# Kernel tuning notes

Hardware: AMD Instinct MI355X
Metric: run time of the kernel (lower is better)

## Reference

```python
"""Hybrid diffusion / flow-matching backbone: one inference step serving two request groups with shared weights.

Each trunk layer (DEPTH of them) is a sandwich-normalised, adaLN-modulated pair of sub-layers:
  1. token-mixing sub-layer with parallel head groups (Hymba-style): one combined input projection whose
     columns are split between
       - mixer A: short gated convolution (LFM2 style), y = B * conv3(C * x), centred width-3 depthwise conv,
       - mixer B: bidirectional RG-LRU (Griffin): per direction a width-4 directional depthwise conv, block-diagonal
         recurrence / input gates, h_t = a_t h_{t-1} + sqrt(1 - a_t^2) (i_t x_t), a_t = sigmoid(L)^(8 r_t);
         the two directions are summed and multiplied by a GeLU gate branch,
     outputs concatenated over head groups into one output projection;
  2. channel mixer: gated MLP with a centred width-3 depthwise conv between up-projection and activation.
Context tokens are modulated by the learned vector c_ctx, latent tokens by the per-request vector c.
Context tokens read only context tokens; the latent RG-LRU scans start from the final context scan state of
their own direction; convolutions treat context and latent as separate sequences.
Latent tokens form a grid with GRID_W columns; on odd layers the token-mixing sub-layer of the latent stream runs
in column-major grid order (rows = L // GRID_W), on even layers in row-major order.

Inputs:
  x_prompt (BATCH, SEQ, D_MODEL)           context tokens of new requests
  x_sample (DEC_BATCH, DEC_SEQ, D_MODEL)   noisy latent tokens at one denoising step
  state_h  (DEC_BATCH, DEPTH, 2, D_RNN)    cached final context RG-LRU states [forward, backward] per layer
  c        (DEC_BATCH, D_MODEL)            conditioning vectors of the denoising requests
  c_ctx    (D_MODEL,)                      learned context modulation vector
  then the stacked per-layer weights.
Output tuple:
  y_prompt    (BATCH, SEQ, D_MODEL)
  y_sample    (DEC_BATCH, DEC_SEQ, D_MODEL)
  new_state_h (BATCH, DEPTH, 2, D_RNN)     final context RG-LRU states of group (i), layout of state_h
"""
import jax, jax.numpy as jnp
from jax import lax

D_MODEL = 2048
BATCH = 16
SEQ = 256
DEPTH = 4
DEC_BATCH = 8
DEC_SEQ = 4096

GRID_W = 64
D_MIX = D_MODEL
D_CONV = D_MIX // 2
D_RNN = D_MIX - D_CONV
N_RNN_HEADS = 16
RNN_HEAD_DIM = D_RNN // N_RNN_HEADS
CONV_A_W = 3
RNN_CONV_W = 4
FFN_CONV_W = 3
D_FF = 3 * D_MODEL
RGLRU_C = 8.0
D_IN = 3 * D_CONV + 2 * D_RNN
N_MOD = 6
EPS = 1e-6


def rmsnorm(x, g):
    xf = x.astype(jnp.float32)
    var = jnp.mean(xf * xf, axis=-1, keepdims=True)
    return (xf * lax.rsqrt(var + EPS) * g.astype(jnp.float32)).astype(x.dtype)


def centred_dwconv(x, w):
    k = w.shape[0]
    p = k // 2
    length = x.shape[1]
    xp = jnp.pad(x, ((0, 0), (p, p), (0, 0)))
    return sum(xp[:, i:i + length] * w[i] for i in range(k))


def directional_dwconv(x, w, b):
    k = w.shape[0]
    length = x.shape[1]
    xp = jnp.pad(x, ((0, 0), (k - 1, 0), (0, 0)))
    return sum(xp[:, i:i + length] * w[i] for i in range(k)) + b


def _linear_combine(left, right):
    a1, b1 = left
    a2, b2 = right
    return a1 * a2, a2 * b1 + b2


def rglru_direction(x, conv_w, conv_b, w_a, b_a, w_x, b_x, lam, h0):
    bsz, length, _ = x.shape
    xc = directional_dwconv(x, conv_w, conv_b)
    xh = xc.reshape(bsz, length, N_RNN_HEADS, RNN_HEAD_DIM)
    r = jax.nn.sigmoid(jnp.einsum("blhi,hij->blhj", xh, w_a).reshape(bsz, length, D_RNN) + b_a)
    i = jax.nn.sigmoid(jnp.einsum("blhi,hij->blhj", xh, w_x).reshape(bsz, length, D_RNN) + b_x)
    log_a = -RGLRU_C * r.astype(jnp.float32) * jax.nn.softplus(-lam.astype(jnp.float32))
    a = jnp.exp(log_a)
    v = jnp.sqrt(-jnp.expm1(2.0 * log_a)) * (i * xc).astype(jnp.float32)
    a_cum, h_from_zero = lax.associative_scan(_linear_combine, (a, v), axis=1)
    h = h_from_zero + a_cum * h0.astype(jnp.float32)[:, None, :]
    return h.astype(x.dtype), h[:, -1].astype(x.dtype)


def token_mixers(u, h0, w_in, conv_a_w, rnn_conv_w, rnn_conv_b, rnn_w_a, rnn_b_a,
                 rnn_w_x, rnn_b_x, rnn_lam, w_out):
    proj = u @ w_in
    bg, cg, xa, xr, gr = jnp.split(
        proj, [D_CONV, 2 * D_CONV, 3 * D_CONV, 3 * D_CONV + D_RNN], axis=-1)
    y_a = bg * centred_dwconv(cg * xa, conv_a_w)
    h_f, last_f = rglru_direction(xr, rnn_conv_w[0], rnn_conv_b[0], rnn_w_a[0], rnn_b_a[0],
                                  rnn_w_x[0], rnn_b_x[0], rnn_lam[0], h0[:, 0])
    h_b, last_b = rglru_direction(xr[:, ::-1], rnn_conv_w[1], rnn_conv_b[1], rnn_w_a[1], rnn_b_a[1],
                                  rnn_w_x[1], rnn_b_x[1], rnn_lam[1], h0[:, 1])
    y_b = (h_f + h_b[:, ::-1]) * jax.nn.gelu(gr)
    y = jnp.concatenate([y_a, y_b], axis=-1) @ w_out
    return y, jnp.stack([last_f, last_b], axis=1)


def conv_ffn(u, w_up, conv_w, w_down):
    h = centred_dwconv(u @ w_up, conv_w)
    g, v = jnp.split(h, 2, axis=-1)
    return (jax.nn.gelu(g) * v) @ w_down


def to_col_major(x, rows):
    b, length, d = x.shape
    return x.reshape(b, rows, GRID_W, d).transpose(0, 2, 1, 3).reshape(b, length, d)


def to_row_major(x, rows):
    b, length, d = x.shape
    return x.reshape(b, GRID_W, rows, d).transpose(0, 2, 1, 3).reshape(b, length, d)


def trunk_layer(x, mod, h0, col_rows, norm_g, w_in, conv_a_w, rnn_conv_w, rnn_conv_b,
                rnn_w_a, rnn_b_a, rnn_w_x, rnn_b_x, rnn_lam, w_out, ffn_up, ffn_conv_w, ffn_down):
    sh1, sc1, g1, sh2, sc2, g2 = jnp.split(mod, N_MOD, axis=-1)
    u = rmsnorm(x, norm_g[0]) * (1.0 + sc1) + sh1
    if col_rows is not None:
        u = to_col_major(u, col_rows)
    y, h_last = token_mixers(u, h0, w_in, conv_a_w, rnn_conv_w, rnn_conv_b, rnn_w_a, rnn_b_a,
                             rnn_w_x, rnn_b_x, rnn_lam, w_out)
    if col_rows is not None:
        y = to_row_major(y, col_rows)
    x = x + g1 * rmsnorm(y, norm_g[1])
    u = rmsnorm(x, norm_g[2]) * (1.0 + sc2) + sh2
    x = x + g2 * rmsnorm(conv_ffn(u, ffn_up, ffn_conv_w, ffn_down), norm_g[3])
    return x, h_last


def setup_inputs(seed: int = 0) -> dict:
    key = jax.random.key(seed)
    ks = jax.random.split(key, 24)
    f32 = jnp.float32
    nrm = lambda k, shape, s: jax.random.normal(k, shape, f32) * s
    a0 = jax.random.uniform(ks[16], (DEPTH, 2, D_RNN), f32, 0.9, 0.999)
    return {
        "x_prompt": nrm(ks[0], (BATCH, SEQ, D_MODEL), 1.0),
        "x_sample": nrm(ks[1], (DEC_BATCH, DEC_SEQ, D_MODEL), 1.0),
        "state_h": nrm(ks[2], (DEC_BATCH, DEPTH, 2, D_RNN), 0.5),
        "c": nrm(ks[3], (DEC_BATCH, D_MODEL), 1.0),
        "c_ctx": nrm(ks[4], (D_MODEL,), 1.0),
        "w_ada": nrm(ks[5], (DEPTH, D_MODEL, N_MOD * D_MODEL), 0.5 * D_MODEL ** -0.5),
        "b_ada": nrm(ks[6], (DEPTH, N_MOD * D_MODEL), 0.01),
        "norm_g": 1.0 + nrm(ks[7], (DEPTH, 4, D_MODEL), 0.05),
        "w_in": nrm(ks[8], (DEPTH, D_MODEL, D_IN), D_MODEL ** -0.5),
        "conv_a_w": nrm(ks[9], (DEPTH, CONV_A_W, D_CONV), CONV_A_W ** -0.5),
        "rnn_conv_w": nrm(ks[10], (DEPTH, 2, RNN_CONV_W, D_RNN), RNN_CONV_W ** -0.5),
        "rnn_conv_b": nrm(ks[11], (DEPTH, 2, D_RNN), 0.01),
        "rnn_w_a": nrm(ks[12], (DEPTH, 2, N_RNN_HEADS, RNN_HEAD_DIM, RNN_HEAD_DIM), RNN_HEAD_DIM ** -0.5),
        "rnn_b_a": nrm(ks[13], (DEPTH, 2, D_RNN), 0.01),
        "rnn_w_x": nrm(ks[14], (DEPTH, 2, N_RNN_HEADS, RNN_HEAD_DIM, RNN_HEAD_DIM), RNN_HEAD_DIM ** -0.5),
        "rnn_b_x": nrm(ks[15], (DEPTH, 2, D_RNN), 0.01),
        "rnn_lam": jnp.log(a0) - jnp.log1p(-a0),
        "w_out": nrm(ks[17], (DEPTH, D_MIX, D_MODEL), D_MIX ** -0.5),
        "ffn_up": nrm(ks[18], (DEPTH, D_MODEL, 2 * D_FF), D_MODEL ** -0.5),
        "ffn_conv_w": nrm(ks[19], (DEPTH, FFN_CONV_W, 2 * D_FF), FFN_CONV_W ** -0.5),
        "ffn_down": nrm(ks[20], (DEPTH, D_FF, D_MODEL), D_FF ** -0.5),
    }


def reference(x_prompt, x_sample, state_h, c, c_ctx, w_ada, b_ada, norm_g, w_in, conv_a_w,
              rnn_conv_w, rnn_conv_b, rnn_w_a, rnn_b_a, rnn_w_x, rnn_b_x, rnn_lam, w_out,
              ffn_up, ffn_conv_w, ffn_down):
    rows = x_sample.shape[1] // GRID_W
    h_zero = jnp.zeros((x_prompt.shape[0], 2, D_RNN), x_prompt.dtype)
    xp, xs = x_prompt, x_sample
    ctx_states = []
    for l in range(DEPTH):
        lw = (norm_g[l], w_in[l], conv_a_w[l], rnn_conv_w[l], rnn_conv_b[l], rnn_w_a[l], rnn_b_a[l],
              rnn_w_x[l], rnn_b_x[l], rnn_lam[l], w_out[l], ffn_up[l], ffn_conv_w[l], ffn_down[l])
        mod_ctx = (jax.nn.silu(c_ctx) @ w_ada[l] + b_ada[l])[None, None, :]
        mod_lat = (jax.nn.silu(c) @ w_ada[l] + b_ada[l])[:, None, :]
        xp, h_ctx = trunk_layer(xp, mod_ctx, h_zero, None, *lw)
        ctx_states.append(h_ctx)
        xs, _ = trunk_layer(xs, mod_lat, state_h[:, l], rows if l % 2 == 1 else None, *lw)
    new_state_h = jnp.stack(ctx_states, axis=1)
    return (xp, xs, new_state_h)
```

## Files before the change

kernel.hip:

```cpp
#include <hip/hip_runtime.h>
#include <cstdio>
#include <cstdint>

#ifndef PROBE_DUP
#define PROBE_DUP 0
#endif
#ifndef MK_SINGLE
#define MK_SINGLE 1
#endif

namespace pg8 {
#define PG8_LAS __attribute__((address_space(3)))
typedef unsigned short bf16_t;
typedef short bf16x8 __attribute__((ext_vector_type(8)));
typedef float f32x4 __attribute__((ext_vector_type(4)));
typedef unsigned u32x4 __attribute__((ext_vector_type(4)));
constexpr int BM = 256, BK = 64, HALF = 128, HTB = HALF * BK * 2, STAGE_BYTES = 8 * HTB, NXCD = 8, WGM = 8;

__host__ __device__ __forceinline__ int lds_byte(int r, int c) { const int st = (r >> 4) * 2 + (c >> 5), rr = r & 15, cc = c & 31, ob = rr * 64 + cc * 2; return st * 1024 + (ob ^ (((ob >> 9) & 1) << 5)); }
__host__ __device__ __forceinline__ void stage_rc(int b, int& R, int& C) { const int st = b / 1024, sb = b % 1024, swz = sb ^ (((sb >> 9) & 1) << 5); R = (st >> 1) * 16 + swz / 64; C = (st & 1) * 32 + (swz % 64) / 2; }
__host__ __device__ __forceinline__ int perm32(int rho) { const int n = rho >> 4, i = rho & 15; return 8 * (i >> 2) + 4 * n + (i & 3); }

struct Unit { int pm, pn; };
struct Gemm { const bf16_t* A; const bf16_t* Bt; int M, N, K; };

struct StaticOrder {
    int nM, nN, nwg, G, c;
    __host__ __device__ void init(int M, int N, int G_, int c_) { nM = M / BM; nN = N / BM; nwg = nM * nN; G = G_; c = c_; }
    __host__ __device__ bool next(int i, Unit& u) const {
        const long L = (long)i * G + c; if (L >= nwg) return false;
        int wgid = (int)L; { const int q = nwg / NXCD, r = nwg % NXCD, xcd = wgid % NXCD, off = wgid / NXCD; wgid = (xcd < r ? xcd * (q + 1) : r * (q + 1) + (xcd - r) * q) + off; }
        const int nig = WGM * nN, gid = wgid / nig, fm = gid * WGM, gsz = (nM - fm) < WGM ? (nM - fm) : WGM;
        u.pm = fm + ((wgid % nig) % gsz); u.pn = (wgid % nig) / gsz; return true;
    }
    __device__ __forceinline__ void a_ready(const Unit&) const {}
    __device__ __forceinline__ void done(const Unit&) const {}
};

__device__ __forceinline__ unsigned cvt_pk_bf16(float lo, float hi) { unsigned r; asm volatile("v_cvt_pk_bf16_f32 %0, %1, %2" : "=v"(r) : "v"(lo), "v"(hi)); return r; }

struct EpiBf16Store {
    static constexpr bool PERM = true, AFTER_DRAIN = false;
    bf16_t* O; int ldc;
    __device__ __forceinline__ void operator()(const f32x4 (&acc)[2][2][4][2], const Unit& u, int wr, int wc, int fr, int fq, PG8_LAS unsigned char*) const {
        const int row0 = u.pm * BM + wr * 64 + fr, col0 = u.pn * BM + wc * 32 + 8 * fq;
#pragma unroll
        for (int ai = 0; ai < 2; ++ai)
#pragma unroll
            for (int m = 0; m < 4; ++m) { bf16_t* rowp = O + (size_t)(row0 + ai * HALF + m * 16) * ldc + col0;
#pragma unroll
                for (int bj = 0; bj < 2; ++bj) { const f32x4 v0 = acc[ai][bj][m][0], v1 = acc[ai][bj][m][1];
                    u32x4 w; w.x = cvt_pk_bf16(v0[0], v0[1]); w.y = cvt_pk_bf16(v0[2], v0[3]); w.z = cvt_pk_bf16(v1[0], v1[1]); w.w = cvt_pk_bf16(v1[2], v1[3]);
                    *(u32x4*)(rowp + bj * HALF) = w; } }
    }
};
struct EpiF32Store {
    static constexpr bool PERM = false, AFTER_DRAIN = false;
    float* C; int ldc;
    __device__ __forceinline__ void operator()(const f32x4 (&acc)[2][2][4][2], const Unit& u, int wr, int wc, int fr, int fq, PG8_LAS unsigned char*) const {
        const int row0 = u.pm * BM + wr * 64 + fr, col0 = u.pn * BM + wc * 32 + 4 * fq;
#pragma unroll
        for (int ai = 0; ai < 2; ++ai)
#pragma unroll
            for (int m = 0; m < 4; ++m) { float* rowp = C + (size_t)(row0 + ai * HALF + m * 16) * ldc + col0;
#pragma unroll
                for (int bj = 0; bj < 2; ++bj)
#pragma unroll
                    for (int n = 0; n < 2; ++n) *(f32x4*)(rowp + bj * HALF + n * 16) = acc[ai][bj][m][n]; }
    }
};

template <class Epi, class Sched, bool ALIGN_EPI = false, bool SP2 = false>
__device__ __forceinline__ void gemm_phase(PG8_LAS unsigned char* lds, PG8_LAS unsigned char* xlds, const Gemm g, const Sched& S, const Epi& E) {
    int tid = threadIdx.x; asm volatile("" : "+v"(tid));
    const int wid = __builtin_amdgcn_readfirstlane(tid >> 6), lane = tid & 63, wr = wid >> 2, wc = wid & 3, fr = lane & 15, fq = lane >> 4;
    const int K = g.K, nt = K / BK;
    unsigned voffA[2], voffB[2];
#pragma unroll
    for (int i = 0; i < 2; ++i) { int R, C; stage_rc(tid * 16 + i * 8192, R, C); const int Rb = Epi::PERM ? ((R & ~31) + perm32(R & 31)) : R;
        voffA[i] = (unsigned)(R * K + C) * 2u; voffB[i] = (unsigned)(Rb * K + C) * 2u; }
    const size_t kstep = (size_t)(BK * 2);
    const size_t hstep = (size_t)HALF * K * 2;
    const size_t tstep = 2 * hstep;
    const unsigned ldsw = (unsigned)wid * 1024u;
    const int aoff = lds_byte(wr * 64 + fr, fq * 8), boff = lds_byte(wc * 32 + fr, fq * 8);
#define PG8_SA(b, h) (((b) * 2 + (h)) * HTB)
#define PG8_SB(b, h) ((4 + (b) * 2 + (h)) * HTB)
#define PG8_STAGE(bufoff, gbase, voff) do { _Pragma("unroll") for (int _i = 0; _i < 2; ++_i) \
        __builtin_amdgcn_global_load_lds((const unsigned*)((const char*)(gbase) + (voff)[_i]), (PG8_LAS unsigned*)(lds + (bufoff) + ldsw + _i * 8192), 16, 0, 0); } while (0)
#define PG8_LDA(dst, b, h) do { _Pragma("unroll") for (int m = 0; m < 4; ++m) _Pragma("unroll") for (int k = 0; k < 2; ++k) dst[m][k] = *(const PG8_LAS bf16x8*)(lds + PG8_SA(b, h) + aoff + m * 2048 + k * 1024); } while (0)
#define PG8_LDB(dst, b, h) do { _Pragma("unroll") for (int n = 0; n < 2; ++n) _Pragma("unroll") for (int k = 0; k < 2; ++k) dst[n][k] = *(const PG8_LAS bf16x8*)(lds + PG8_SB(b, h) + boff + n * 2048 + k * 1024); } while (0)
#define PG8_MMA(ai, bj, At, Bt) do { __builtin_amdgcn_s_setprio(1); _Pragma("unroll") for (int m = 0; m < 4; ++m) _Pragma("unroll") for (int n = 0; n < 2; ++n) _Pragma("unroll") for (int k = 0; k < 2; ++k) \
        acc[ai][bj][m][n] = __builtin_amdgcn_mfma_f32_16x16x32_bf16(Bt[n][k], At[m][k], acc[ai][bj][m][n], 0, 0, 0); __builtin_amdgcn_s_setprio(0); } while (0)
#define PG8_WAIT_V(n) asm volatile("s_waitcnt vmcnt(" #n ")" ::: "memory")
#define PG8_WAIT_L(n) asm volatile("s_waitcnt lgkmcnt(" #n ")" ::: "memory")
#define PG8_BAR __builtin_amdgcn_s_barrier()
#define PG8_SCHED __builtin_amdgcn_sched_barrier(0)
    Unit cur, nxt; int ui = 0;
    if (!S.next(0, cur)) return;
    f32x4 acc[2][2][4][2];
#pragma unroll
    for (int a = 0; a < 2; ++a)
#pragma unroll
        for (int b = 0; b < 2; ++b)
#pragma unroll
            for (int m = 0; m < 4; ++m)
#pragma unroll
                for (int n = 0; n < 2; ++n) acc[a][b][m][n] = (f32x4){0.f, 0.f, 0.f, 0.f};
    bf16x8 At[4][2], B0[2][2], B1[2][2];
    const char* cA = (const char*)g.A + (size_t)cur.pm * tstep; const char* cB = (const char*)g.Bt + (size_t)cur.pn * tstep;
    S.a_ready(cur);
    if constexpr (SP2) {
        PG8_STAGE(PG8_SB(0, 0), cB, voffB); PG8_STAGE(PG8_SB(0, 1), cB + hstep, voffB); PG8_STAGE(PG8_SA(0, 0), cA, voffA); PG8_STAGE(PG8_SA(0, 1), cA + hstep, voffA);
        if (wr == 1) PG8_BAR;
        PG8_WAIT_V(2); PG8_BAR;
        PG8_STAGE(PG8_SB(1, 0), cB + kstep, voffB); PG8_STAGE(PG8_SA(1, 0), cA + kstep, voffA); PG8_STAGE(PG8_SB(1, 1), cB + hstep + kstep, voffB);
        PG8_WAIT_V(6); PG8_BAR;
    } else {
        PG8_STAGE(PG8_SB(0, 0), cB, voffB); PG8_STAGE(PG8_SA(0, 0), cA, voffA); PG8_STAGE(PG8_SB(0, 1), cB + hstep, voffB); PG8_STAGE(PG8_SA(0, 1), cA + hstep, voffA);
        if (wr == 1) PG8_BAR;
        PG8_WAIT_V(4); PG8_BAR;
        PG8_STAGE(PG8_SB(1, 0), cB + kstep, voffB); PG8_STAGE(PG8_SA(1, 0), cA + kstep, voffA); PG8_STAGE(PG8_SB(1, 1), cB + hstep + kstep, voffB);
        PG8_WAIT_V(6); PG8_BAR;
    }
    for (;;) {
        const bool has_next = S.next(ui + 1, nxt);
        const char* nA = has_next ? (const char*)g.A + (size_t)nxt.pm * tstep : cA; const char* nB = has_next ? (const char*)g.Bt + (size_t)nxt.pn * tstep : cB;
        for (int t = 0; t < nt; t += 2) {
            const bool last = (t == nt - 2);
            const char* a1 = cA + (size_t)(t + 1) * kstep;
            const char* a2 = last ? nA : cA + (size_t)(t + 2) * kstep; const char* b2 = last ? nB : cB + (size_t)(t + 2) * kstep;
            const char* a3 = a2 + kstep; const char* b3 = b2 + kstep;
            if (last && has_next) S.a_ready(nxt);
            if constexpr (SP2) {
            PG8_LDB(B0, 0, 0); PG8_LDB(B1, 0, 1); PG8_SCHED; PG8_LDA(At, 0, 0); PG8_STAGE(PG8_SA(1, 1), a1 + hstep, voffA);
            PG8_WAIT_V(8); PG8_WAIT_L(0); PG8_BAR; PG8_MMA(0, 0, At, B0); PG8_MMA(0, 1, At, B1); PG8_BAR; PG8_SCHED;
            PG8_LDA(At, 0, 1); PG8_STAGE(PG8_SB(0, 0), b2, voffB); PG8_STAGE(PG8_SB(0, 1), b2 + hstep, voffB); PG8_STAGE(PG8_SA(0, 0), a2, voffA);
            PG8_WAIT_V(8); PG8_WAIT_L(0); PG8_BAR; PG8_MMA(1, 0, At, B0); PG8_MMA(1, 1, At, B1); PG8_BAR; PG8_SCHED;
            PG8_LDB(B0, 1, 0); PG8_LDB(B1, 1, 1); PG8_SCHED; PG8_LDA(At, 1, 0); PG8_STAGE(PG8_SA(0, 1), a2 + hstep, voffA);
            PG8_WAIT_V(8); PG8_WAIT_L(0); PG8_BAR; PG8_MMA(0, 0, At, B0); PG8_MMA(0, 1, At, B1); PG8_BAR; PG8_SCHED;
            PG8_LDA(At, 1, 1); PG8_STAGE(PG8_SB(1, 0), b3, voffB); PG8_STAGE(PG8_SB(1, 1), b3 + hstep, voffB); PG8_STAGE(PG8_SA(1, 0), a3, voffA);
            PG8_WAIT_V(8); PG8_WAIT_L(0); PG8_BAR; PG8_MMA(1, 0, At, B0); PG8_MMA(1, 1, At, B1); PG8_BAR; PG8_SCHED;
            } else {
            PG8_LDB(B0, 0, 0); PG8_SCHED; PG8_LDA(At, 0, 0); PG8_STAGE(PG8_SA(1, 1), a1 + hstep, voffA);
            PG8_WAIT_L(8); PG8_BAR; PG8_WAIT_L(0); PG8_MMA(0, 0, At, B0); PG8_BAR; PG8_SCHED;
            PG8_LDB(B1, 0, 1); PG8_STAGE(PG8_SB(0, 0), b2, voffB);
            PG8_BAR; PG8_WAIT_L(0); PG8_MMA(0, 1, At, B1); PG8_BAR;
            PG8_LDA(At, 0, 1); PG8_STAGE(PG8_SA(0, 0), a2, voffA);
            PG8_BAR; PG8_WAIT_L(0); PG8_MMA(1, 0, At, B0); PG8_BAR; PG8_SCHED;
            PG8_STAGE(PG8_SB(0, 1), b2 + hstep, voffB);
            PG8_WAIT_V(6); PG8_BAR; PG8_MMA(1, 1, At, B1); PG8_BAR;
            PG8_LDB(B0, 1, 0); PG8_SCHED; PG8_LDA(At, 1, 0); PG8_STAGE(PG8_SA(0, 1), a2 + hstep, voffA);
            PG8_WAIT_L(8); PG8_BAR; PG8_WAIT_L(0); PG8_MMA(0, 0, At, B0); PG8_BAR; PG8_SCHED;
            PG8_LDB(B1, 1, 1); PG8_STAGE(PG8_SB(1, 0), b3, voffB);
            PG8_BAR; PG8_WAIT_L(0); PG8_MMA(0, 1, At, B1); PG8_BAR;
            PG8_LDA(At, 1, 1); PG8_STAGE(PG8_SA(1, 0), a3, voffA);
            PG8_BAR; PG8_WAIT_L(0); PG8_MMA(1, 0, At, B0); PG8_BAR; PG8_SCHED;
            PG8_STAGE(PG8_SB(1, 1), b3 + hstep, voffB);
            PG8_WAIT_V(6); PG8_BAR; PG8_MMA(1, 1, At, B1); PG8_BAR;
            }
        }
        if constexpr (ALIGN_EPI) { if (wr == 0) PG8_BAR; }
        if constexpr (!Epi::AFTER_DRAIN) { E(acc, cur, wr, wc, fr, fq, xlds); S.done(cur); }
        if (!has_next) break;
#pragma unroll
        for (int a = 0; a < 2; ++a)
#pragma unroll
            for (int b = 0; b < 2; ++b)
#pragma unroll
                for (int m = 0; m < 4; ++m)
#pragma unroll
                    for (int n = 0; n < 2; ++n) acc[a][b][m][n] = (f32x4){0.f, 0.f, 0.f, 0.f};
        cur = nxt; cA = nA; cB = nB; ++ui;
        if constexpr (ALIGN_EPI) { if (wr == 1) PG8_BAR; }
    }
    PG8_WAIT_V(0);
    if constexpr (!ALIGN_EPI) { if (wr == 0) PG8_BAR; }
    PG8_BAR;
#undef PG8_SA
#undef PG8_SB
#undef PG8_STAGE
#undef PG8_LDA
#undef PG8_LDB
#undef PG8_MMA
#undef PG8_WAIT_V
#undef PG8_WAIT_L
#undef PG8_BAR
#undef PG8_SCHED
}
}

constexpr int NWAVES = 8;
constexpr int D = 2048, DEPTH = 4;
constexpr int NB_CTX = 16, L_CTX = 256, NB_LAT = 8, L_LAT = 4096;
constexpr int M_CTX = NB_CTX * L_CTX, M_LAT = NB_LAT * L_LAT, M = M_CTX + M_LAT;
constexpr int DCONV = 1024, DRNN = 1024, NH = 16, HD = 64, DIN = 5120, DFF = 6144, NUP = 12288;
constexpr int NVEC = 9;
constexpr int NMODC = 6 * D;
constexpr float EPS = 1e-6f;
constexpr int NCHUNK = M / 64;

constexpr size_t MiB = 1u << 20;
constexpr size_t WS_CTL = 0, CTL_ZERO_BYTES = 64 * 1024;
constexpr size_t WS_MODV = 1 * MiB;
constexpr size_t WS_SUMM = 3 * MiB;
constexpr size_t WS_GATEW = 13 * MiB;
constexpr size_t WS_W = 48 * MiB;
constexpr size_t W_LAYER = 100 * MiB, W_IN_OFF = 0, W_OUT_OFF = 20 * MiB, W_UP_OFF = 28 * MiB, W_DOWN_OFF = 76 * MiB;
constexpr size_t WS_A = 448 * MiB;
constexpr size_t WS_BIG = 592 * MiB;
constexpr size_t WS_Y = 1024 * MiB;
constexpr size_t WS_HPRE = 1312 * MiB;
constexpr size_t WS_END = 1408 * MiB;
constexpr int CW_BAR = 1024;

constexpr int RING_BYTES = 131072;
constexpr int MISC_OFF = 155648;
constexpr int LDS_BYTES = 156160;

#define GAS __attribute__((address_space(1)))
#define LAS __attribute__((address_space(3)))
typedef unsigned short bf16;
typedef unsigned v4u __attribute__((ext_vector_type(4)));
typedef unsigned v2u __attribute__((ext_vector_type(2)));
typedef float f32x4 __attribute__((ext_vector_type(4)));
typedef float f32x2 __attribute__((ext_vector_type(2)));
#define LDS_WAIT() asm volatile("s_waitcnt lgkmcnt(0)" ::: "memory")
__device__ __forceinline__ unsigned f2bf(float f) { unsigned u = __builtin_bit_cast(unsigned, f); return (u + 0x7fffu + ((u >> 16) & 1u)) >> 16; }
__device__ __forceinline__ unsigned pk2(float lo, float hi) { return f2bf(lo) | (f2bf(hi) << 16); }
__device__ __forceinline__ float bf2f(unsigned short b) { return __builtin_bit_cast(float, ((unsigned)b) << 16); }
__device__ __forceinline__ float bflo(unsigned w) { return __builtin_bit_cast(float, w << 16); }
__device__ __forceinline__ float bfhi(unsigned w) { return __builtin_bit_cast(float, w & 0xffff0000u); }
__device__ __forceinline__ float sigmoidf_(float x) { return 1.f / (1.f + __expf(-x)); }
__device__ __forceinline__ float gelu_tanh(float x) { const float u = 1.5957691216057308f * (x + 0.044715f * x * x * x); return x / (1.f + __expf(-u)); }
__device__ __forceinline__ float wave_sum(float v) {
#pragma unroll
    for (int o = 1; o < 64; o <<= 1) v += __shfl_xor(v, o);
    return v;
}

#define XB_TMO      128
#define XB_XCNT(j)  (256  + 64 * (j))
#define XB_XSUB(j)  (1280 + 64 * (j))
#define XB_XGEN(j)  (2304 + 64 * (j))
#define XB_TOP      3328
#define XB_TOPGEN   3392
#define XCD_BAR_WORDS 3456
#define XB_SPIN_CAP (1u << 18)
__device__ __forceinline__ unsigned xb_ld(unsigned* p)              { return __hip_atomic_load(p, __ATOMIC_RELAXED, __HIP_MEMORY_SCOPE_AGENT); }
__device__ __forceinline__ unsigned xb_add(unsigned* p, unsigned v) { return __hip_atomic_fetch_add(p, v, __ATOMIC_RELAXED, __HIP_MEMORY_SCOPE_AGENT); }
__device__ __forceinline__ unsigned xb_xcc_id() { return (unsigned)__builtin_amdgcn_s_getreg((3 << 11) | 20) & 0xFu; }
#define XB_SPIN(cond, bar) do { unsigned _sp = 0; while (cond) { __builtin_amdgcn_s_sleep(1); \
    if ((++_sp & 255u) == 0u) { if (xb_ld(&(bar)[XB_TMO])) break; if (_sp > XB_SPIN_CAP) { atomicAdd(&(bar)[XB_TMO], 1u); break; } } } } while (0)
struct XcdBarrier { unsigned* bar; unsigned x; volatile LAS unsigned* st; };
__device__ __forceinline__ XcdBarrier xcd_barrier_post(unsigned* bar, volatile LAS unsigned* st) {
    XcdBarrier b; b.bar = bar; b.x = xb_xcc_id(); b.st = st;
    if (threadIdx.x == 0) (void)xb_add(&bar[XB_XCNT(b.x)], 1u);
    return b;
}
__device__ __forceinline__ void xcd_barrier_complete(unsigned* bar, unsigned x, unsigned& nloc, unsigned& nx) {
    const unsigned G = gridDim.x * gridDim.y * gridDim.z;
    unsigned sum, cnt, mine, sp = 0u;
    for (;;) {
        sum = 0u; cnt = 0u; mine = 0u;
#pragma unroll
        for (unsigned j = 0; j < 16; ++j) { const unsigned c = xb_ld(&bar[XB_XCNT(j)]); sum += c; cnt += (c > 0u) ? 1u : 0u; mine = (j == x) ? c : mine; }
        if (sum == G) break;
        __builtin_amdgcn_s_sleep(1);
        if ((++sp & 255u) == 0u) { if (xb_ld(&bar[XB_TMO])) break; if (sp > XB_SPIN_CAP) { atomicAdd(&bar[XB_TMO], 1u); break; } }
    }
    nloc = mine > 0u ? mine : 1u; nx = cnt > 0u ? cnt : 1u;
}
__device__ __forceinline__ void xcd_barrier(const XcdBarrier& b) {
    asm volatile("s_waitcnt vmcnt(0)" ::: "memory");
    __syncthreads();
    if (threadIdx.x == 0) {
        unsigned* bar = b.bar;
        __builtin_amdgcn_s_waitcnt(0);
        unsigned nloc = b.st[0], nx = b.st[1];
        if (nloc == 0u) { xcd_barrier_complete(bar, b.x, nloc, nx); b.st[0] = nloc; b.st[1] = nx; }
        const unsigned old = xb_add(&bar[XB_XSUB(b.x)], 1u);
        const unsigned gen = old / nloc;
        if (old + 1u == (gen + 1u) * nloc) {
            __builtin_amdgcn_fence(__ATOMIC_RELEASE, "agent");
            asm volatile("s_waitcnt vmcnt(0)" ::: "memory");
            const unsigned og = xb_add(&bar[XB_TOP], 1u);
            const unsigned tg = og / nx;
            if (og + 1u == (tg + 1u) * nx) xb_add(&bar[XB_TOPGEN], 1u);
            else XB_SPIN(xb_ld(&bar[XB_TOPGEN]) == tg, bar);
            __builtin_amdgcn_fence(__ATOMIC_ACQUIRE, "agent");
            xb_add(&bar[XB_XGEN(b.x)], 1u);
            asm volatile("s_waitcnt vmcnt(0)" ::: "memory");
        } else {
            XB_SPIN(xb_ld(&bar[XB_XGEN(b.x)]) == gen, bar);
            __builtin_amdgcn_fence(__ATOMIC_ACQUIRE, "agent");
            asm volatile("s_waitcnt vmcnt(0)" ::: "memory");
        }
    }
    __syncthreads();
}

struct Args {
    const float* in[21];
    float* out; unsigned char* ws;
    int ph_lo, ph_hi;
    int rep[6];
};
enum { I_XP = 0, I_XS, I_STATE, I_C, I_CCTX, I_WADA, I_BADA, I_NORMG, I_WIN, I_CONVA, I_RCW, I_RCB, I_RWA, I_RBA, I_RWX, I_RBX, I_RLAM, I_WOUT, I_FUP, I_FCW, I_FDOWN };

__device__ __forceinline__ void transpose_item(const float* W, int K, int N, bf16* WT, int k0, int n0, int dst_row0, LAS float* scr, int lane) {
#pragma unroll 8
    for (int i = 0; i < 32; ++i) { const int kk = 2 * i + (lane >> 5); scr[kk * 33 + (lane & 31)] = W[(size_t)(k0 + kk) * N + n0 + (lane & 31)]; }
    LDS_WAIT(); asm volatile("" ::: "memory");
    const int c = lane & 7;
#pragma unroll
    for (int j = 0; j < 4; ++j) { const int n = (lane >> 3) + 8 * j; const LAS float* s = scr + (8 * c) * 33 + n;
        v4u o; o.x = pk2(s[0 * 33], s[1 * 33]); o.y = pk2(s[2 * 33], s[3 * 33]); o.z = pk2(s[4 * 33], s[5 * 33]); o.w = pk2(s[6 * 33], s[7 * 33]);
        *(GAS v4u*)(WT + (size_t)(dst_row0 + n) * K + k0 + 8 * c) = o; }
    LDS_WAIT(); asm volatile("" ::: "memory");
}
constexpr int TI_IN = (D / 64) * (DIN / 32), TI_OUT = (D / 64) * (D / 32), TI_UP = (D / 64) * (NUP / 32), TI_DOWN = (DFF / 64) * (D / 32);
constexpr int TI_LAYER = TI_IN + TI_OUT + TI_UP + TI_DOWN;

__device__ __forceinline__ void pre_transposes(const Args& a, LAS unsigned char* lds, int gw, int NGW, int wave, int lane) {
    LAS float* scr = (LAS float*)(lds + wave * 16384);
    for (int it = gw; it < DEPTH * 2 * 2 * NH * 2; it += NGW) {
        const int half = it & 1, mat = it >> 1, hd = mat & 15, gate = (mat >> 4) & 1, ld = mat >> 5;
        const float* W = (gate ? a.in[I_RWX] : a.in[I_RWA]) + (size_t)(ld * NH + hd) * 64 * 64;
        transpose_item(W, 64, 64, (bf16*)(a.ws + WS_GATEW) + (size_t)((ld * 2 + gate) * NH + hd) * 64 * 64, 0, 32 * half, 32 * half, scr, lane);
    }
    for (int it = gw; it < DEPTH * TI_LAYER; it += NGW) {
        const int l = it / TI_LAYER; int r = it % TI_LAYER;
        bf16* wl = (bf16*)(a.ws + WS_W + (size_t)l * W_LAYER);
        if (r < TI_IN) { const int nblk = DIN / 32, kb = r / nblk, nb = r % nblk;
            transpose_item(a.in[I_WIN] + (size_t)l * D * DIN, D, DIN, (bf16*)((unsigned char*)wl + W_IN_OFF), 64 * kb, 32 * nb, 32 * nb, scr, lane); continue; }
        r -= TI_IN;
        if (r < TI_OUT) { const int nblk = D / 32, kb = r / nblk, nb = r % nblk;
            transpose_item(a.in[I_WOUT] + (size_t)l * D * D, D, D, (bf16*)((unsigned char*)wl + W_OUT_OFF), 64 * kb, 32 * nb, 32 * nb, scr, lane); continue; }
        r -= TI_OUT;
        if (r < TI_UP) { const int nblk = NUP / 32, kb = r / nblk, nb = r % nblk; const int n0 = 32 * nb;
            const int dst = (n0 < DFF) ? ((n0 >> 7) * 256 + (n0 & 127)) : ((((n0 - DFF) >> 7) * 256) + 128 + ((n0 - DFF) & 127));
            transpose_item(a.in[I_FUP] + (size_t)l * D * NUP, D, NUP, (bf16*)((unsigned char*)wl + W_UP_OFF), 64 * kb, n0, dst, scr, lane); continue; }
        r -= TI_UP;
        { const int nblk = D / 32, kb = r / nblk, nb = r % nblk;
            transpose_item(a.in[I_FDOWN] + (size_t)l * DFF * D, DFF, D, (bf16*)((unsigned char*)wl + W_DOWN_OFF), 64 * kb, 32 * nb, 32 * nb, scr, lane); }
    }
}

__device__ __forceinline__ void pre_mod(const Args& a, LAS unsigned char* lds, int tid, int wave, int lane) {
    LAS float* s = (LAS float*)lds;
    LAS float* red = s + NVEC * D;
    for (int i = tid; i < NVEC * D; i += NWAVES * 64) { const int v = i / D, k = i % D; const float c = (v == 0) ? a.in[I_CCTX][k] : a.in[I_C][(v - 1) * D + k]; s[i] = c / (1.f + __expf(-c)); }
    __syncthreads();
    float* modv = (float*)(a.ws + WS_MODV);
    const int cl = tid & 15, ks = tid >> 4;
    for (int item = blockIdx.x; item < DEPTH * (NMODC / 64); item += gridDim.x) {
        const int l = item / (NMODC / 64), n0 = (item % (NMODC / 64)) * 64;
        float acc[NVEC][4];
#pragma unroll
        for (int v = 0; v < NVEC; ++v) { acc[v][0] = 0.f; acc[v][1] = 0.f; acc[v][2] = 0.f; acc[v][3] = 0.f; }
// ... 249 lines not shown
                const int off = t * XROW + (cb * 32 + r) * 2;
                const float g = bf2f(*(const LAS unsigned short*)(xt + off));
                LAS unsigned short* p = (LAS unsigned short*)(hft + off);
                *p = (unsigned short)f2bf(bf2f(*p) * gelu_tanh(g));
            }
    bf16* ymix = (bf16*)(a.ws + WS_A) + DCONV + h * 64;
    const int sub = lane & 7, rsel = lane >> 3;
#pragma unroll
    for (int r0 = 0; r0 < 64; r0 += 8) {
        const int rr = r0 + rsel;
        const v4u val = *(const LAS v4u*)(hft + rr * XROW + sub * 16);
        *(v4u*)(ymix + (size_t)tok_of(q, q.s0 + rr) * D + sub * 8) = val;
    }
}

__device__ __forceinline__ void mixa_item(const Args& a, int layer, int item, int lane) {
    const int g4 = item & 3, c = item >> 2, ch0 = g4 * 256 + lane * 4;
    const SeqInfo q = seq_info(c, layer);
    const bf16* proj = (const bf16*)(a.ws + WS_BIG);
    bf16* ymix = (bf16*)(a.ws + WS_A);
    const f32x4 w0 = *(const f32x4*)(a.in[I_CONVA] + (size_t)(layer * 3 + 0) * DCONV + ch0);
    const f32x4 w1 = *(const f32x4*)(a.in[I_CONVA] + (size_t)(layer * 3 + 1) * DCONV + ch0);
    const f32x4 w2 = *(const f32x4*)(a.in[I_CONVA] + (size_t)(layer * 3 + 2) * DCONV + ch0);
    auto cx_at = [&](int s) -> f32x4 {
        if (s < 0 || s >= q.L) return (f32x4){0.f, 0.f, 0.f, 0.f};
        const bf16* row = proj + (size_t)tok_of(q, s) * DIN + ch0;
        const v2u cg = *(const v2u*)(row + DCONV), xa = *(const v2u*)(row + 2 * DCONV);
        return (f32x4){bflo(cg.x) * bflo(xa.x), bfhi(cg.x) * bfhi(xa.x), bflo(cg.y) * bflo(xa.y), bfhi(cg.y) * bfhi(xa.y)};
    };
    f32x4 cm = cx_at(q.s0 - 1), cc = cx_at(q.s0);
    for (int blk = 0; blk < 8; ++blk) {
        f32x4 cn[8]; v2u bg[8];
#pragma unroll
        for (int e = 0; e < 8; ++e) { const int s = q.s0 + 8 * blk + e; cn[e] = cx_at(s + 1); bg[e] = *(const v2u*)(proj + (size_t)tok_of(q, s) * DIN + ch0); }
#pragma unroll
        for (int e = 0; e < 8; ++e) {
            const int s = q.s0 + 8 * blk + e;
            const f32x4 hv = w0 * cm + w1 * cc + w2 * cn[e];
            const f32x4 bv = (f32x4){bflo(bg[e].x), bfhi(bg[e].x), bflo(bg[e].y), bfhi(bg[e].y)};
            const f32x4 o = bv * hv;
            v2u ov; ov.x = pk2(o.x, o.y); ov.y = pk2(o.z, o.w);
            *(v2u*)(ymix + (size_t)tok_of(q, s) * D + ch0) = ov;
            cm = cc; cc = cn[e];
        }
    }
}

__device__ __forceinline__ void convgate_item(const Args& a, int layer, int chunk, int item, int lane) {
    const int cgp = item % 12, rb = item / 12, r0 = rb * 8, ch0 = cgp * 512 + lane * 8;
    const int seqlen = (chunk == 0) ? L_CTX : L_LAT;
    const bf16* hp = (const bf16*)(a.ws + WS_HPRE) + (size_t)((ch0 >> 7) * 256 + (ch0 & 127));
    bf16* act = (bf16*)(a.ws + WS_BIG) + (size_t)(chunk * 4096) * DFF + ch0;
    const float* cw = a.in[I_FCW] + (size_t)layer * 3 * NUP;
    float wg[3][8], wv[3][8];
#pragma unroll
    for (int t = 0; t < 3; ++t)
#pragma unroll
        for (int e = 0; e < 8; ++e) { wg[t][e] = cw[t * NUP + ch0 + e]; wv[t][e] = cw[t * NUP + DFF + ch0 + e]; }
    v4u rg[10], rv[10];
#pragma unroll
    for (int i = 0; i < 10; ++i) {
        const int r = r0 - 1 + i;
        const bool ok = (i == 0) ? ((r0 % seqlen) != 0) : (i == 9) ? (((r0 + 8) % seqlen) != 0) : true;
        if (ok) { rg[i] = *(const v4u*)(hp + (size_t)r * NUP); rv[i] = *(const v4u*)(hp + (size_t)r * NUP + 128); }
        else { rg[i] = (v4u){0u, 0u, 0u, 0u}; rv[i] = (v4u){0u, 0u, 0u, 0u}; }
    }
#pragma unroll
    for (int i = 1; i <= 8; ++i) {
        float o[8];
#pragma unroll
        for (int e2 = 0; e2 < 4; ++e2) {
            const unsigned gm = rg[i - 1][e2], gc = rg[i][e2], gn = rg[i + 1][e2], vm = rv[i - 1][e2], vc = rv[i][e2], vn = rv[i + 1][e2];
            const float hg0 = wg[0][2 * e2] * bflo(gm) + wg[1][2 * e2] * bflo(gc) + wg[2][2 * e2] * bflo(gn);
            const float hg1 = wg[0][2 * e2 + 1] * bfhi(gm) + wg[1][2 * e2 + 1] * bfhi(gc) + wg[2][2 * e2 + 1] * bfhi(gn);
            const float hv0 = wv[0][2 * e2] * bflo(vm) + wv[1][2 * e2] * bflo(vc) + wv[2][2 * e2] * bflo(vn);
            const float hv1 = wv[0][2 * e2 + 1] * bfhi(vm) + wv[1][2 * e2 + 1] * bfhi(vc) + wv[2][2 * e2 + 1] * bfhi(vn);
            o[2 * e2] = gelu_tanh(hg0) * hv0; o[2 * e2 + 1] = gelu_tanh(hg1) * hv1;
        }
        v4u ov; ov.x = pk2(o[0], o[1]); ov.y = pk2(o[2], o[3]); ov.z = pk2(o[4], o[5]); ov.w = pk2(o[6], o[7]);
        *(v4u*)(act + (size_t)(r0 + i - 1) * DFF) = ov;
    }
}

constexpr int PH_PRE = 0, PH_NORM0 = 1, PH_LAYER0 = 2, NPL = 25, N_PHASES = PH_LAYER0 + DEPTH * NPL;

__global__ void __launch_bounds__(NWAVES * 64, 2) fwd_kernel(Args args) {
    extern __shared__ __attribute__((aligned(16))) unsigned char lds_raw[];
    LAS unsigned char* lds = (LAS unsigned char*)lds_raw;
    volatile LAS unsigned* MISC = (volatile LAS unsigned*)(lds + MISC_OFF);
    const int G = gridDim.x, NGW = G * NWAVES;
    const int lo = args.ph_lo, hi = args.ph_hi;
#define PHASE_IDS int tid = threadIdx.x; asm volatile("" : "+v"(tid)); const int lane = tid & 63, wave = __builtin_amdgcn_readfirstlane(tid >> 6), gw = blockIdx.x * NWAVES + wave; (void)lane; (void)gw;
    if (threadIdx.x < 32) MISC[threadIdx.x] = 0u;
    __syncthreads();
    XcdBarrier bar; bar.bar = (unsigned*)(args.ws + WS_CTL) + CW_BAR; bar.x = 0; bar.st = nullptr;
    if (hi - lo > 1) bar = xcd_barrier_post((unsigned*)(args.ws + WS_CTL) + CW_BAR, MISC + 8);
#define IN(k) (lo <= (k) && (k) < hi)
#define SEAM(k) do { if (IN(k) && IN((k) + 1)) xcd_barrier(bar); } while (0)
    unsigned char* ws = args.ws;

    if (IN(PH_PRE)) { for (int rep = 0; rep < args.rep[4]; ++rep) { PHASE_IDS pre_transposes(args, lds, gw, NGW, wave, lane); __syncthreads(); pre_mod(args, lds, tid, wave, lane); __syncthreads(); } }
    SEAM(PH_PRE);
    if (IN(PH_NORM0)) { PHASE_IDS resnorm_rows<false, true>(args, gw, NGW, lane, args.in[I_XP], args.in[I_XS], nullptr, 0, 0, 0); }
    SEAM(PH_NORM0);

    for (int l = 0; l < DEPTH; ++l) {
        const int pb = PH_LAYER0 + l * NPL;
        const bf16* wl = (const bf16*)(ws + WS_W + (size_t)l * W_LAYER);
        if (IN(pb + 0)) for (int rep = 0; rep < args.rep[0]; ++rep) {
            pg8::Gemm g{(const bf16*)(ws + WS_A), (const bf16*)((const unsigned char*)wl + W_IN_OFF), M, DIN, D}; pg8::StaticOrder S; S.init(M, DIN, G, (int)blockIdx.x);
            pg8::EpiBf16Store E{(bf16*)(ws + WS_BIG), DIN};
            pg8::gemm_phase<pg8::EpiBf16Store, pg8::StaticOrder, true, true>(lds, lds + RING_BYTES, g, S, E);
        }
        SEAM(pb + 0);
        if (IN(pb + 1)) for (int rep = 0; rep < args.rep[1]; ++rep) { PHASE_IDS LAS unsigned char* xt = lds + wave * WAVE_LDS; for (int it = gw; it < NCHUNK * NH * 2; it += NGW) scan_summary_item(args, l, it, lane, xt); }
        SEAM(pb + 1);
        if (IN(pb + 2)) for (int rep = 0; rep < args.rep[2]; ++rep) {
            PHASE_IDS
            LAS unsigned char* xt = lds + wave * WAVE_LDS;
            for (int it = gw; it < NCHUNK * NH + NCHUNK * 4; it += NGW) { if (it < NCHUNK * NH) mixb_item(args, l, it, lane, xt); else mixa_item(args, l, it - NCHUNK * NH, lane); }
        }
        SEAM(pb + 2);
        if (IN(pb + 3)) for (int rep = 0; rep < args.rep[0]; ++rep) {
            pg8::Gemm g{(const bf16*)(ws + WS_A), (const bf16*)((const unsigned char*)wl + W_OUT_OFF), M, D, D}; pg8::StaticOrder S; S.init(M, D, G, (int)blockIdx.x);
            pg8::EpiF32Store E{(float*)(ws + WS_Y), D};
            pg8::gemm_phase<pg8::EpiF32Store, pg8::StaticOrder, true, true>(lds, lds + RING_BYTES, g, S, E);
        }
        SEAM(pb + 3);
        if (IN(pb + 4)) { PHASE_IDS resnorm_rows<true, true>(args, gw, NGW, lane, args.out, args.out + (size_t)M_CTX * D, (const float*)(ws + WS_Y), l, 2, l); }
        SEAM(pb + 4);
        for (int k = 0; k < 9; ++k) {
            if (IN(pb + 5 + 2 * k)) for (int rep = 0; rep < args.rep[0]; ++rep) {
                pg8::Gemm g{(const bf16*)(ws + WS_A) + (size_t)k * 4096 * D, (const bf16*)((const unsigned char*)wl + W_UP_OFF), 4096, NUP, D}; pg8::StaticOrder S; S.init(4096, NUP, G, (int)blockIdx.x);
                pg8::EpiBf16Store E{(bf16*)(ws + WS_HPRE), NUP};
                pg8::gemm_phase<pg8::EpiBf16Store, pg8::StaticOrder, true, true>(lds, lds + RING_BYTES, g, S, E);
            }
            SEAM(pb + 5 + 2 * k);
            if (IN(pb + 6 + 2 * k)) for (int rep = 0; rep < args.rep[3]; ++rep) { PHASE_IDS for (int it = gw; it < 512 * 12; it += NGW) convgate_item(args, l, k, it, lane); }
            SEAM(pb + 6 + 2 * k);
        }
        if (IN(pb + 23)) for (int rep = 0; rep < args.rep[0]; ++rep) {
            pg8::Gemm g{(const bf16*)(ws + WS_BIG), (const bf16*)((const unsigned char*)wl + W_DOWN_OFF), M, D, DFF}; pg8::StaticOrder S; S.init(M, D, G, (int)blockIdx.x);
            pg8::EpiF32Store E{(float*)(ws + WS_Y), D};
            pg8::gemm_phase<pg8::EpiF32Store, pg8::StaticOrder, true, true>(lds, lds + RING_BYTES, g, S, E);
        }
        SEAM(pb + 23);
        if (IN(pb + 24)) {
            PHASE_IDS
            if (l + 1 < DEPTH) resnorm_rows<true, true>(args, gw, NGW, lane, args.out, args.out + (size_t)M_CTX * D, (const float*)(ws + WS_Y), l, 5, l + 1);
            else resnorm_rows<true, false>(args, gw, NGW, lane, args.out, args.out + (size_t)M_CTX * D, (const float*)(ws + WS_Y), l, 5, l);
        }
        if (l + 1 < DEPTH) SEAM(pb + 24);
    }
#undef IN
#undef SEAM
}

extern "C" void kernel_launch(void* const* d_in, const int* in_sizes, int n_in, void* d_out, int out_size, void* d_ws, size_t ws_size, hipStream_t stream) {
    static int grid = 0;
    if (grid == 0) {
        if (n_in != 21 || ws_size < WS_END) { fprintf(stderr, "kernel_launch: expected 21 inputs and >= %zu bytes of workspace; got n_in %d, ws %zu\n", (size_t)WS_END, n_in, ws_size); grid = -1; return; }
        int dev = 0, cus = 0, per_cu = 0;
        if (hipGetDevice(&dev) != hipSuccess || hipDeviceGetAttribute(&cus, hipDeviceAttributeMultiprocessorCount, dev) != hipSuccess) { grid = -1; return; }
        if (hipFuncSetAttribute((const void*)fwd_kernel, hipFuncAttributeMaxDynamicSharedMemorySize, LDS_BYTES) != hipSuccess) { fprintf(stderr, "kernel_launch: hipFuncSetAttribute failed\n"); grid = -1; return; }
        if (hipOccupancyMaxActiveBlocksPerMultiprocessor(&per_cu, (const void*)fwd_kernel, NWAVES * 64, LDS_BYTES) != hipSuccess || per_cu < 1) { fprintf(stderr, "kernel_launch: occupancy query reports %d blocks per CU\n", per_cu); }
        (void)hipGetLastError();
        grid = cus;
    }
    if (grid < 0) return;
    (void)hipMemsetAsync((char*)d_ws + WS_CTL, 0, CTL_ZERO_BYTES, stream);
    Args a{};
    for (int i = 0; i < 21; ++i) a.in[i] = (const float*)d_in[i];
    a.out = (float*)d_out; a.ws = (unsigned char*)d_ws;
    for (int i = 0; i < 6; ++i) a.rep[i] = ((PROBE_DUP >> i) & 1) ? 2 : 1;
#if MK_SINGLE
    a.ph_lo = 0; a.ph_hi = N_PHASES;
    hipLaunchKernelGGL(fwd_kernel, dim3(grid), dim3(NWAVES * 64), LDS_BYTES, stream, a);
#else
    for (int p = 0; p < N_PHASES; ++p) { a.ph_lo = p; a.ph_hi = p + 1; hipLaunchKernelGGL(fwd_kernel, dim3(grid), dim3(NWAVES * 64), LDS_BYTES, stream, a); }
#endif
}
```

Baseline: 18.33 ms.

## Fuse FFN depthwise conv and GeLU gate into up-projection GEMM epilogue

Replaces the nine chunked FFN up-projection GEMMs, each followed by a separate conv-gate pass through a bf16 pre-activation buffer, with one full-M up-projection GEMM. Its epilogue applies the width-3 depthwise conv, the tanh-GeLU and the gating directly, using lane rotations and LDS exchange of tile-boundary rows. Tile-edge rows are saved to a workspace so a small fixup phase can recompute the conv at rows that cross tile boundaries within a latent sequence. This removes the large intermediate write and read and many grid barriers, at the cost of a heavier GEMM epilogue, extra LDS barriers and a fixup pass.

```diff
diff --git a/kernel.hip b/kernel.hip
--- a/kernel.hip
+++ b/kernel.hip
@@ -67,6 +67,98 @@
                 for (int bj = 0; bj < 2; ++bj)
 #pragma unroll
                     for (int n = 0; n < 2; ++n) *(f32x4*)(rowp + bj * HALF + n * 16) = acc[ai][bj][m][n]; }
+    }
+};
+
+
+#ifndef EPI_DPP
+#define EPI_DPP 0
+#endif
+__device__ __forceinline__ float rotr1_16(float x, int lane) {
+#if EPI_DPP
+    return __builtin_bit_cast(float, __builtin_amdgcn_update_dpp(0, __builtin_bit_cast(int, x), 0x121, 0xF, 0xF, false));
+#else
+    return __shfl(x, (lane & 48) | ((lane + 15) & 15));
+#endif
+}
+__device__ __forceinline__ float rotl1_16(float x, int lane) {
+#if EPI_DPP
+    return __builtin_bit_cast(float, __builtin_amdgcn_update_dpp(0, __builtin_bit_cast(int, x), 0x12F, 0xF, 0xF, false));
+#else
+    return __shfl(x, (lane & 48) | ((lane + 1) & 15));
+#endif
+}
+__device__ __forceinline__ float gelu_tanh_f(float x) { const float u = 1.5957691216057308f * (x + 0.044715f * x * x * x); return x * __builtin_amdgcn_rcpf(1.f + __builtin_amdgcn_exp2f(-1.4426950408889634f * u)); }
+struct EpiConvGate {
+    static constexpr bool PERM = true, AFTER_DRAIN = false;
+    bf16_t* act; int ldc; const float* cw; float* edge; int nup, dff;
+    __device__ __forceinline__ void operator()(const f32x4 (&acc)[2][2][4][2], const Unit& u, int wr, int wc, int fr, int fq, PG8_LAS unsigned char* xlds) const {
+        PG8_LAS float* ex = (PG8_LAS float*)xlds;
+        const int lane = fq * 16 + fr, ucol = wc * 32 + 8 * fq;
+#pragma unroll
+        for (int ai = 0; ai < 2; ++ai)
+#pragma unroll
+            for (int bj = 0; bj < 2; ++bj)
+#pragma unroll
+                for (int n = 0; n < 2; ++n) {
+                    if (fr == 0)  *(PG8_LAS f32x4*)(ex + (2 * (2 * ai + wr) + 0) * 256 + 128 * bj + ucol + 4 * n) = acc[ai][bj][0][n];
+                    if (fr == 15) *(PG8_LAS f32x4*)(ex + (2 * (2 * ai + wr) + 1) * 256 + 128 * bj + ucol + 4 * n) = acc[ai][bj][3][n];
+                }
+        float* eb = edge + (size_t)u.pm * 4 * nup + u.pn * 256 + ucol;
+        if (wr == 0 && fr < 2) {
+#pragma unroll
+            for (int bj = 0; bj < 2; ++bj)
+#pragma unroll
+                for (int n = 0; n < 2; ++n) *(f32x4*)(eb + (size_t)fr * nup + 128 * bj + 4 * n) = acc[0][bj][0][n];
+        }
+        if (wr == 1 && fr >= 14) {
+#pragma unroll
+            for (int bj = 0; bj < 2; ++bj)
+#pragma unroll
+                for (int n = 0; n < 2; ++n) *(f32x4*)(eb + (size_t)(fr - 12) * nup + 128 * bj + 4 * n) = acc[1][bj][3][n];
+        }
+        PG8_LAS float* wb = ex + 8 * 256;
+        { const int tid = (wr * 4 + wc) * 64 + lane;
+          if (tid < 192) { const int t = tid >> 6, part = tid & 63, gv = part >> 5, c4 = part & 31;
+              *(PG8_LAS f32x4*)(wb + (t * 2 + gv) * 128 + 4 * c4) = *(const f32x4*)(cw + (size_t)t * nup + gv * dff + u.pn * 128 + 4 * c4); } }
+        asm volatile("s_waitcnt lgkmcnt(0)" ::: "memory"); __builtin_amdgcn_s_barrier(); asm volatile("" ::: "memory");
+        const int chn0 = u.pn * 128 + ucol;
+        const int row0 = u.pm * BM + wr * 64 + fr;
+#pragma unroll
+        for (int n = 0; n < 2; ++n) {
+#pragma unroll
+            for (int ai = 0; ai < 2; ++ai) {
+                const int sp = 2 * (2 * ai + wr) - 1, sn = 2 * (2 * ai + wr) + 2;
+                float og[4][4];
+#pragma unroll
+                for (int bj = 0; bj < 2; ++bj) {
+                    const f32x4 bprev = (sp >= 0) ? *(const PG8_LAS f32x4*)(ex + sp * 256 + 128 * bj + ucol + 4 * n) : (f32x4){0.f, 0.f, 0.f, 0.f};
+                    const f32x4 bnext = (sn <= 7) ? *(const PG8_LAS f32x4*)(ex + sn * 256 + 128 * bj + ucol + 4 * n) : (f32x4){0.f, 0.f, 0.f, 0.f};
+                    const f32x4 w0 = *(const PG8_LAS f32x4*)(wb + (0 * 2 + bj) * 128 + ucol + 4 * n), w1 = *(const PG8_LAS f32x4*)(wb + (1 * 2 + bj) * 128 + ucol + 4 * n),
+                                w2 = *(const PG8_LAS f32x4*)(wb + (2 * 2 + bj) * 128 + ucol + 4 * n);
+#pragma unroll
+                    for (int e = 0; e < 4; ++e) {
+                        float x[4], rr[4], rl[4];
+#pragma unroll
+                        for (int m = 0; m < 4; ++m) { x[m] = acc[ai][bj][m][n][e]; rr[m] = rotr1_16(x[m], lane); rl[m] = rotl1_16(x[m], lane); }
+#pragma unroll
+                        for (int m = 0; m < 4; ++m) {
+                            const float pe = (m > 0) ? rr[m > 0 ? m - 1 : 0] : bprev[e];
+                            const float ne = (m < 3) ? rl[m < 3 ? m + 1 : 3] : bnext[e];
+                            const float prev = (fr > 0) ? rr[m] : pe, next = (fr < 15) ? rl[m] : ne;
+                            const float hv = w0[e] * prev + w1[e] * x[m] + w2[e] * next;
+                            if (bj == 0) og[m][e] = gelu_tanh_f(hv); else og[m][e] *= hv;
+                        }
+                    }
+                }
+#pragma unroll
+                for (int m = 0; m < 4; ++m) {
+                    typedef unsigned u32x2 __attribute__((ext_vector_type(2)));
+                    u32x2 w2; w2.x = cvt_pk_bf16(og[m][0], og[m][1]); w2.y = cvt_pk_bf16(og[m][2], og[m][3]);
+                    *(u32x2*)(act + (size_t)(row0 + ai * HALF + m * 16) * ldc + chn0 + 4 * n) = w2;
+                }
+            }
+        }
     }
 };
 
@@ -205,6 +297,7 @@
 constexpr size_t WS_MODV = 1 * MiB;
 constexpr size_t WS_SUMM = 3 * MiB;
 constexpr size_t WS_GATEW = 13 * MiB;
+constexpr size_t WS_EDGE = 16 * MiB;
 constexpr size_t WS_W = 48 * MiB;
 constexpr size_t W_LAYER = 100 * MiB, W_IN_OFF = 0, W_OUT_OFF = 20 * MiB, W_UP_OFF = 28 * MiB, W_DOWN_OFF = 76 * MiB;
 constexpr size_t WS_A = 448 * MiB;
@@ -275,7 +368,7 @@
     asm volatile("s_waitcnt vmcnt(0)" ::: "memory");
     __syncthreads();
     if (threadIdx.x == 0) {
-        unsigned* bar = b.bar;
+        unsigned* bar = b.bar; asm volatile("" : "+s"(bar));
         __builtin_amdgcn_s_waitcnt(0);
         unsigned nloc = b.st[0], nx = b.st[1];
         if (nloc == 0u) { xcd_barrier_complete(bar, b.x, nloc, nx); b.st[0] = nloc; b.st[1] = nx; }
@@ -691,7 +784,26 @@
     }
 }
 
-constexpr int PH_PRE = 0, PH_NORM0 = 1, PH_LAYER0 = 2, NPL = 25, N_PHASES = PH_LAYER0 + DEPTH * NPL;
+__device__ __forceinline__ void ffn_fixup(const Args& a, int layer, int gtid, int nthreads) {
+    const float* edge = (const float*)(a.ws + WS_EDGE);
+    const float* cw = a.in[I_FCW] + (size_t)layer * 3 * NUP;
+    bf16* act = (bf16*)(a.ws + WS_BIG);
+    for (int it = gtid; it < NB_LAT * 15 * (DFF / 4) * 2; it += nthreads) {
+        const int which = it & 1, cq = (it >> 1) % (DFF / 4), bi = (it >> 1) / (DFF / 4);
+        const int pm = 16 + (bi / 15) * 16 + (bi % 15), chn = 4 * cq, ug = (chn >> 7) * 256 + (chn & 127);
+        const float* e0 = edge + (size_t)pm * 4 * NUP, * e1 = edge + (size_t)(pm + 1) * 4 * NUP;
+        const float* pp = which ? e0 + 3 * (size_t)NUP : e0 + 2 * (size_t)NUP;
+        const float* pc = which ? e1 : e0 + 3 * (size_t)NUP;
+        const float* pn = which ? e1 + NUP : e1;
+        f32x4 hg = *(const f32x4*)(cw + chn) * *(const f32x4*)(pp + ug) + *(const f32x4*)(cw + NUP + chn) * *(const f32x4*)(pc + ug) + *(const f32x4*)(cw + 2 * (size_t)NUP + chn) * *(const f32x4*)(pn + ug);
+        f32x4 hv = *(const f32x4*)(cw + DFF + chn) * *(const f32x4*)(pp + ug + 128) + *(const f32x4*)(cw + NUP + DFF + chn) * *(const f32x4*)(pc + ug + 128) + *(const f32x4*)(cw + 2 * (size_t)NUP + DFF + chn) * *(const f32x4*)(pn + ug + 128);
+        const size_t R = (size_t)pm * 256 + 255 + which;
+        v2u o; o.x = pk2(gelu_tanh(hg.x) * hv.x, gelu_tanh(hg.y) * hv.y); o.y = pk2(gelu_tanh(hg.z) * hv.z, gelu_tanh(hg.w) * hv.w);
+        *(v2u*)(act + R * DFF + chn) = o;
+    }
+}
+
+constexpr int PH_PRE = 0, PH_NORM0 = 1, PH_LAYER0 = 2, NPL = 9, N_PHASES = PH_LAYER0 + DEPTH * NPL;
 
 __global__ void __launch_bounds__(NWAVES * 64, 2) fwd_kernel(Args args) {
     extern __shared__ __attribute__((aligned(16))) unsigned char lds_raw[];
@@ -738,28 +850,26 @@
         SEAM(pb + 3);
         if (IN(pb + 4)) { PHASE_IDS resnorm_rows<true, true>(args, gw, NGW, lane, args.out, args.out + (size_t)M_CTX * D, (const float*)(ws + WS_Y), l, 2, l); }
         SEAM(pb + 4);
-        for (int k = 0; k < 9; ++k) {
-            if (IN(pb + 5 + 2 * k)) for (int rep = 0; rep < args.rep[0]; ++rep) {
-                pg8::Gemm g{(const bf16*)(ws + WS_A) + (size_t)k * 4096 * D, (const bf16*)((const unsigned char*)wl + W_UP_OFF), 4096, NUP, D}; pg8::StaticOrder S; S.init(4096, NUP, G, (int)blockIdx.x);
-                pg8::EpiBf16Store E{(bf16*)(ws + WS_HPRE), NUP};
-                pg8::gemm_phase<pg8::EpiBf16Store, pg8::StaticOrder, true, true>(lds, lds + RING_BYTES, g, S, E);
-            }
-            SEAM(pb + 5 + 2 * k);
-            if (IN(pb + 6 + 2 * k)) for (int rep = 0; rep < args.rep[3]; ++rep) { PHASE_IDS for (int it = gw; it < 512 * 12; it += NGW) convgate_item(args, l, k, it, lane); }
-            SEAM(pb + 6 + 2 * k);
-        }
-        if (IN(pb + 23)) for (int rep = 0; rep < args.rep[0]; ++rep) {
+        if (IN(pb + 5)) for (int rep = 0; rep < args.rep[0]; ++rep) {
+            pg8::Gemm g{(const bf16*)(ws + WS_A), (const bf16*)((const unsigned char*)wl + W_UP_OFF), M, NUP, D}; pg8::StaticOrder S; S.init(M, NUP, G, (int)blockIdx.x);
+            pg8::EpiConvGate E{(bf16*)(ws + WS_BIG), DFF, args.in[I_FCW] + (size_t)l * 3 * NUP, (float*)(ws + WS_EDGE), NUP, DFF};
+            pg8::gemm_phase<pg8::EpiConvGate, pg8::StaticOrder, true, true>(lds, lds + RING_BYTES, g, S, E);
+        }
+        SEAM(pb + 5);
+        if (IN(pb + 6)) { PHASE_IDS ffn_fixup(args, l, blockIdx.x * (NWAVES * 64) + tid, G * NWAVES * 64); }
+        SEAM(pb + 6);
+        if (IN(pb + 7)) for (int rep = 0; rep < args.rep[0]; ++rep) {
             pg8::Gemm g{(const bf16*)(ws + WS_BIG), (const bf16*)((const unsigned char*)wl + W_DOWN_OFF), M, D, DFF}; pg8::StaticOrder S; S.init(M, D, G, (int)blockIdx.x);
             pg8::EpiF32Store E{(float*)(ws + WS_Y), D};
             pg8::gemm_phase<pg8::EpiF32Store, pg8::StaticOrder, true, true>(lds, lds + RING_BYTES, g, S, E);
         }
-        SEAM(pb + 23);
-        if (IN(pb + 24)) {
+        SEAM(pb + 7);
+        if (IN(pb + 8)) {
             PHASE_IDS
             if (l + 1 < DEPTH) resnorm_rows<true, true>(args, gw, NGW, lane, args.out, args.out + (size_t)M_CTX * D, (const float*)(ws + WS_Y), l, 5, l + 1);
             else resnorm_rows<true, false>(args, gw, NGW, lane, args.out, args.out + (size_t)M_CTX * D, (const float*)(ws + WS_Y), l, 5, l);
         }
-        if (l + 1 < DEPTH) SEAM(pb + 24);
+        if (l + 1 < DEPTH) SEAM(pb + 8);
     }
 #undef IN
 #undef SEAM
```

New measurement: 17.50 ms. -4.5%, faster.
